# Performance work log

Hardware: AMD Instinct MI355X
Metric: run time of the kernel (lower is better)

The kernel has to match this reference:

```python
"""One inference step (DEPTH layers) of a hybrid decoder: parallel RWKV-7 time mixing and LFM2-style gated short convolution branches, merged by per-channel sigmoid gates, then a causal ConvFFN (SwiGLU with a width-3 causal depthwise convolution after the up-projection). Pre-RMSNorm, plain residual adds, one final RMSNorm. 16 learned meta tokens are prepended to prompt sequences and dropped from y_prompt.

Inputs:
  x_prompt (BATCH, SEQ, D_MODEL), x_sample (DEC_BATCH, DEC_SEQ, D_MODEL)
  state_wkv      (DEPTH, DEC_BATCH, N_HEADS, HEAD_SIZE, HEAD_SIZE)  RWKV-7 matrix state [value i, key j]
  state_shift    (DEPTH, DEC_BATCH, RWKV_PROJ)     last projected RWKV row (token shift)
  state_sc_conv  (DEPTH, DEC_BATCH, CONV_W-1, D_CONV)  last 2 rows of C*(W_in x)
  state_ffn_conv (DEPTH, DEC_BATCH, CONV_W-1, 2*D_FF)  last 2 up-projected FFN rows
  then weights.
Output tuple:
  (y_prompt (BATCH, SEQ, D_MODEL), y_sample (DEC_BATCH, DEC_SEQ, D_MODEL),
   wkv_prompt (DEPTH, BATCH, N_HEADS, HEAD_SIZE, HEAD_SIZE), wkv_sample (DEPTH, DEC_BATCH, ...),
   shift_prompt (DEPTH, BATCH, RWKV_PROJ), shift_sample (DEPTH, DEC_BATCH, RWKV_PROJ),
   sc_prompt (DEPTH, BATCH, CONV_W-1, D_CONV), sc_sample (DEPTH, DEC_BATCH, CONV_W-1, D_CONV),
   ffn_prompt (DEPTH, BATCH, CONV_W-1, 2*D_FF), ffn_sample (DEPTH, DEC_BATCH, CONV_W-1, 2*D_FF))
"""
import jax, jax.numpy as jnp
from jax import lax

D_MODEL = 1024
BATCH = 8
SEQ = 2048
DEPTH = 1
DEC_BATCH = 128
DEC_SEQ = 4

N_META = 16
D_RWKV = D_MODEL
HEAD_SIZE = 64
N_HEADS = D_RWKV // HEAD_SIZE
D_DECAY_LORA = 64
D_AAA_LORA = 64
D_GATE_LORA = 160
D_CONV = D_MODEL
CONV_W = 3
D_FF = 2816
RWKV_PROJ = 3 * D_RWKV + D_DECAY_LORA + D_AAA_LORA + D_GATE_LORA
SC_PROJ = 3 * D_CONV
GATE_PROJ = 2 * D_MODEL
P_TOTAL = RWKV_PROJ + SC_PROJ + GATE_PROJ
RMS_EPS = 1e-6
GN_EPS = 64e-5


RWKV_SPLITS = [D_RWKV, 2 * D_RWKV, 3 * D_RWKV, 3 * D_RWKV + D_DECAY_LORA,
               3 * D_RWKV + D_DECAY_LORA + D_AAA_LORA]


def rms_norm(x, g):
    xf = x.astype(jnp.float32)
    y = xf * lax.rsqrt(jnp.mean(xf * xf, axis=-1, keepdims=True) + RMS_EPS)
    return (y * g.astype(jnp.float32)).astype(x.dtype)


def causal_dwconv(u, buf, w):
    T = u.shape[1]
    full = jnp.concatenate([buf.astype(u.dtype), u], axis=1)
    out = full[:, 0:T] * w[0]
    for i in range(1, CONV_W):
        out = out + full[:, i:i + T] * w[i]
    return out, full[:, -(CONV_W - 1):]


def wkv7_scan(S0, r, w, k, v, a, b):
    def step(S, inp):
        r_t, w_t, k_t, v_t, a_t, b_t = inp
        sa = jnp.einsum('bhij,bhj->bhi', S, a_t)
        S = (S * w_t[:, :, None, :] + sa[..., None] * b_t[:, :, None, :]
             + v_t[..., None] * k_t[:, :, None, :])
        y = jnp.einsum('bhij,bhj->bhi', S, r_t)
        return S, y
    seq = tuple(jnp.moveaxis(t, 1, 0) for t in (r, w, k, v, a, b))
    S, ys = lax.scan(step, S0, seq)
    return jnp.moveaxis(ys, 0, 1), S


def hybrid_layer(x, s_wkv, s_shift, s_sc, s_ffn, norm1_g, w_in, b_gate, mu_shift, w0,
                 w_decay_up, a0, w_aaa_up, w_gate_up, k_k, k_a, r_k, lnx_g, lnx_b,
                 w_branch_rwkv, w_branch_sc, conv_sc, w_out, norm2_g, w_up, conv_ffn, w_down):
    Bsz, T, _ = x.shape
    xn = rms_norm(x, norm1_g)
    p = xn @ w_in
    p_rwkv = p[..., :RWKV_PROJ]
    p_sc = p[..., RWKV_PROJ:RWKV_PROJ + SC_PROJ]
    p_gate = p[..., RWKV_PROJ + SC_PROJ:] + b_gate

    prev = jnp.concatenate([s_shift[:, None].astype(p.dtype), p_rwkv[:, :-1]], axis=1)
    xs = p_rwkv + (prev - p_rwkv) * mu_shift
    new_shift = p_rwkv[:, -1]
    r, k, v, xw, xa, xg = jnp.split(xs, RWKV_SPLITS, axis=-1)
    w = -jax.nn.softplus(-(w0 + jnp.tanh(xw) @ w_decay_up)) - 0.5
    a = jax.nn.sigmoid(a0 + xa @ w_aaa_up)
    g = jax.nn.sigmoid(xg) @ w_gate_up
    kk = (k * k_k).reshape(Bsz, T, N_HEADS, HEAD_SIZE).astype(jnp.float32)
    kk = kk / jnp.maximum(jnp.linalg.norm(kk, axis=-1, keepdims=True), 1e-12)
    k = k * (1 + (a - 1) * k_a)
    heads = lambda t: t.reshape(Bsz, T, N_HEADS, HEAD_SIZE).astype(jnp.float32)
    r_h, k_h, v_h, a_h = heads(r), heads(k), heads(v), heads(a)
    decay = jnp.exp(-jnp.exp(heads(w)))
    y, S = wkv7_scan(s_wkv.astype(jnp.float32), r_h, decay, k_h, v_h, -kk, kk * a_h)
    mu = jnp.mean(y, axis=-1, keepdims=True)
    var = jnp.mean(jnp.square(y - mu), axis=-1, keepdims=True)
    yn = ((y - mu) * lax.rsqrt(var + GN_EPS)).reshape(Bsz, T, D_RWKV)
    yn = yn * lnx_g.astype(jnp.float32) + lnx_b.astype(jnp.float32)
    bonus = jnp.sum(r_h * k_h * r_k.astype(jnp.float32), axis=-1, keepdims=True) * v_h
    o_a = ((yn + bonus.reshape(Bsz, T, D_RWKV)).astype(x.dtype) * g) @ w_branch_rwkv

    h, Bg, Cg = jnp.split(p_sc, 3, axis=-1)
    conv_out, new_sc = causal_dwconv(Cg * h, s_sc, conv_sc)
    o_b = (Bg * conv_out) @ w_branch_sc

    ga, gb = jnp.split(jax.nn.sigmoid(p_gate), 2, axis=-1)
    x = x + (ga * o_a + gb * o_b) @ w_out

    xn2 = rms_norm(x, norm2_g)
    up = xn2 @ w_up
    upc, new_ffn = causal_dwconv(up, s_ffn, conv_ffn)
    gate, val = jnp.split(upc, 2, axis=-1)
    x = x + (jax.nn.silu(gate) * val) @ w_down
    return x, S.astype(s_wkv.dtype), new_shift, new_sc, new_ffn


def trunk(x, s_wkv, s_shift, s_sc, s_ffn, layer_params, final_norm_g):
    new_wkv, new_shift, new_sc, new_ffn = [], [], [], []
    for l in range(DEPTH):
        x, a, b, c, d = hybrid_layer(x, s_wkv[l], s_shift[l], s_sc[l], s_ffn[l],
                                     *[prm[l] for prm in layer_params])
        new_wkv.append(a); new_shift.append(b); new_sc.append(c); new_ffn.append(d)
    y = rms_norm(x, final_norm_g)
    return y, jnp.stack(new_wkv), jnp.stack(new_shift), jnp.stack(new_sc), jnp.stack(new_ffn)


def setup_inputs(seed: int = 0) -> dict:
    key = jax.random.key(seed)
    ks = iter(jax.random.split(key, 40))
    nrm = lambda shape, s: jax.random.normal(next(ks), shape, jnp.float32) * s
    L = DEPTH
    return {
        "x_prompt": nrm((BATCH, SEQ, D_MODEL), 1.0),
        "x_sample": nrm((DEC_BATCH, DEC_SEQ, D_MODEL), 1.0),
        "state_wkv": nrm((L, DEC_BATCH, N_HEADS, HEAD_SIZE, HEAD_SIZE), 0.1),
        "state_shift": nrm((L, DEC_BATCH, RWKV_PROJ), 1.0),
        "state_sc_conv": nrm((L, DEC_BATCH, CONV_W - 1, D_CONV), 1.0),
        "state_ffn_conv": nrm((L, DEC_BATCH, CONV_W - 1, 2 * D_FF), 1.0),
        "meta_tokens": nrm((N_META, D_MODEL), 1.0),
        "norm1_g": 1.0 + nrm((L, D_MODEL), 0.02),
        "w_in": nrm((L, D_MODEL, P_TOTAL), D_MODEL ** -0.5),
        "b_gate": nrm((L, GATE_PROJ), 0.02),
        "mu_shift": jax.random.uniform(next(ks), (L, RWKV_PROJ), jnp.float32),
        "w0": nrm((L, D_RWKV), 0.5) - 0.5,
        "w_decay_up": nrm((L, D_DECAY_LORA, D_RWKV), 0.1 * D_DECAY_LORA ** -0.5),
        "a0": nrm((L, D_RWKV), 0.1),
        "w_aaa_up": nrm((L, D_AAA_LORA, D_RWKV), 0.1 * D_AAA_LORA ** -0.5),
        "w_gate_up": nrm((L, D_GATE_LORA, D_RWKV), D_GATE_LORA ** -0.5),
        "k_k": 0.85 + nrm((L, D_RWKV), 0.02),
        "k_a": 1.0 + nrm((L, D_RWKV), 0.02),
        "r_k": nrm((L, N_HEADS, HEAD_SIZE), 0.1),
        "lnx_g": 1.0 + nrm((L, D_RWKV), 0.02),
        "lnx_b": nrm((L, D_RWKV), 0.02),
        "w_branch_rwkv": nrm((L, D_RWKV, D_MODEL), D_RWKV ** -0.5),
        "w_branch_sc": nrm((L, D_CONV, D_MODEL), D_CONV ** -0.5),
        "conv_sc": nrm((L, CONV_W, D_CONV), CONV_W ** -0.5),
        "w_out": nrm((L, D_MODEL, D_MODEL), 0.5 * D_MODEL ** -0.5),
        "norm2_g": 1.0 + nrm((L, D_MODEL), 0.02),
        "w_up": nrm((L, D_MODEL, 2 * D_FF), D_MODEL ** -0.5),
        "conv_ffn": nrm((L, CONV_W, 2 * D_FF), CONV_W ** -0.5),
        "w_down": nrm((L, D_FF, D_MODEL), 0.5 * D_FF ** -0.5),
        "final_norm_g": 1.0 + nrm((D_MODEL,), 0.02),
    }


def reference(x_prompt, x_sample, state_wkv, state_shift, state_sc_conv, state_ffn_conv,
              meta_tokens, norm1_g, w_in, b_gate, mu_shift, w0, w_decay_up, a0, w_aaa_up,
              w_gate_up, k_k, k_a, r_k, lnx_g, lnx_b, w_branch_rwkv, w_branch_sc, conv_sc,
              w_out, norm2_g, w_up, conv_ffn, w_down, final_norm_g):
    layer_params = (norm1_g, w_in, b_gate, mu_shift, w0, w_decay_up, a0, w_aaa_up, w_gate_up,
                    k_k, k_a, r_k, lnx_g, lnx_b, w_branch_rwkv, w_branch_sc, conv_sc, w_out,
                    norm2_g, w_up, conv_ffn, w_down)
    dt = x_prompt.dtype
    Bp = x_prompt.shape[0]
    meta = jnp.broadcast_to(meta_tokens.astype(dt)[None], (Bp, N_META, D_MODEL))
    xp = jnp.concatenate([meta, x_prompt], axis=1)
    z_wkv = jnp.zeros((DEPTH, Bp, N_HEADS, HEAD_SIZE, HEAD_SIZE), dt)
    z_shift = jnp.zeros((DEPTH, Bp, RWKV_PROJ), dt)
    z_sc = jnp.zeros((DEPTH, Bp, CONV_W - 1, D_CONV), dt)
    z_ffn = jnp.zeros((DEPTH, Bp, CONV_W - 1, 2 * D_FF), dt)
    yp, wkv_p, shift_p, sc_p, ffn_p = trunk(xp, z_wkv, z_shift, z_sc, z_ffn, layer_params, final_norm_g)
    y_prompt = yp[:, N_META:]
    y_sample, wkv_s, shift_s, sc_s, ffn_s = trunk(x_sample, state_wkv, state_shift, state_sc_conv,
                                                  state_ffn_conv, layer_params, final_norm_g)
    return (y_prompt, y_sample, wkv_p, wkv_s, shift_p, shift_s, sc_p, sc_s, ffn_p, ffn_s)
```

## Files before the change

### kernel.hip

```cpp
#include <hip/hip_runtime.h>
#include <hip/hip_cooperative_groups.h>
#include <stdint.h>
#include <stdio.h>
namespace cg = cooperative_groups;

#ifndef N_LAUNCH_MODE
#define N_LAUNCH_MODE 1
#endif

typedef _Float16 h16;
typedef _Float16 h16x8 __attribute__((ext_vector_type(8)));
typedef _Float16 h16x4 __attribute__((ext_vector_type(4)));
typedef float f32x16 __attribute__((ext_vector_type(16)));
typedef float f32x4 __attribute__((ext_vector_type(4)));
typedef float f32x2 __attribute__((ext_vector_type(2)));

#define FI __device__ __forceinline__

constexpr int DM = 1024;
constexpr int MTOK = 17024;
constexpr int TPR = 2064;
constexpr int NPTOK = 16512;
constexpr int RWP = 3360;
constexpr int PTOT = 8480;
// ... 502 lines not shown
    const f32x4 u = *(const f32x4*)sp, w = *(const f32x4*)(sp + 64);
    S0a = f32x2{u.x, u.y}; S0b = f32x2{u.z, u.w}; S1a = f32x2{w.x, w.y}; S1b = f32x2{w.z, w.w};
  } else { S0a = f32x2{0.f, 0.f}; S0b = S0a; S1a = S0a; S1b = S0a; }
  const f32x4 kkc = *(const f32x4*)(p.in[I_KK] + chp), kac = *(const f32x4*)(p.in[I_KA] + chp), rkc = *(const f32x4*)(p.in[I_RK] + chp);
  float* RKo = (float*)(p.ws + WS_RK);
  const int nch = (T + 15) >> 4;
  h16x2* YPbase = (h16x2*)(sm + 11264);
  h16x4 Apr, Apk, Apv, Apd, Apa, Ape, Bpr, Bpk, Bpv, Bpd, Bpa, Bpe, Cpr, Cpk, Cpv, Cpd, Cpa, Cpe;
#define SC_LOAD(P, T0) do { int mp = (T0) + rp; if (mp > T - 1) mp = T - 1; const size_t mm = (size_t)(mseq + mp); \
    const h16* pp = PB + mm * 3072 + chp; P##pr = *(const h16x4*)pp; P##pk = *(const h16x4*)(pp + 1024); P##pv = *(const h16x4*)(pp + 2048); \
    P##pd = *(const h16x4*)(DA + mm * DM + chp); P##pa = *(const h16x4*)(AA + mm * DM + chp); \
    P##pe = *(const h16x4*)(DA + (mm - (rp > 0 ? 1 : 0)) * DM + chp); } while (0)
#define SC_PREP(P, BUF, T0) do { float* bb = sm + (BUF) * 5632; \
    const f32x4 r4 = {(float)P##pr[0], (float)P##pr[1], (float)P##pr[2], (float)P##pr[3]}; \
    const f32x4 k4 = {(float)P##pk[0], (float)P##pk[1], (float)P##pk[2], (float)P##pk[3]}; \
    const f32x4 v4 = {(float)P##pv[0], (float)P##pv[1], (float)P##pv[2], (float)P##pv[3]}; \
    const f32x4 lam = {(float)P##pd[0], (float)P##pd[1], (float)P##pd[2], (float)P##pd[3]}; \
    f32x4 lam1 = {(float)P##pe[0], (float)P##pe[1], (float)P##pe[2], (float)P##pe[3]}; \
    if (rp == 0) lam1 = f32x4{1.f, 1.f, 1.f, 1.f}; \
    const f32x4 linv = f32x4{__builtin_amdgcn_rcpf(lam.x), __builtin_amdgcn_rcpf(lam.y), __builtin_amdgcn_rcpf(lam.z), __builtin_amdgcn_rcpf(lam.w)}; \
    const f32x4 a4 = {(float)P##pa[0], (float)P##pa[1], (float)P##pa[2], (float)P##pa[3]}; \
    const f32x4 kkv = k4 * kkc; \
    const float ss = row16_sum(kkv.x * kkv.x + kkv.y * kkv.y + kkv.z * kkv.z + kkv.w * kkv.w); \
    const f32x4 kk = kkv * __builtin_amdgcn_rcpf(fmaxf(__builtin_amdgcn_sqrtf(ss), 1e-12f)); \
    const int o = rp * 64 + cb * 4; \
      \
    const f32x4 kp_ = k4 * (1.f + (a4 - 1.f) * kac); \
    { const f32x4 rk4_ = r4 * kp_ * rkc; const float rks_ = row16_sum((rk4_.x + rk4_.y) + (rk4_.z + rk4_.w)); \
      if (half == 0 && cb == 0 && (T0) + rp < T) RKo[(size_t)(mseq + (T0) + rp) * 16 + head] = rks_; } \
    *(f32x4*)(bb + o) = r4 * lam; *(f32x4*)(bb + 1024 + o) = lam; *(f32x4*)(bb + 2048 + o) = kp_ * linv; \
    if ((cb >> 3) == half) *(f32x4*)(bb + 5120 + rp * 32 + (cb & 7) * 4) = v4;     \
    *(f32x4*)(bb + 3072 + o) = -kk * lam1; *(f32x4*)(bb + 4096 + o) = kk * a4 * linv; } while (0)
#define ST_LOAD(X, TT) do { const float* q_ = bb + (TT) * 64 + cb * 4; \
    X##a = *(const f32x4*)(q_ + 3072); X##b = *(const f32x4*)(q_ + 4096); \
    X##k = *(const f32x4*)(q_ + 2048); X##r = *(const f32x4*)q_; X##v = *(const f32x2*)(bb + 5120 + (TT) * 32 + rp * 2); } while (0)
#define LO(v) f32x2{(v).x, (v).y}
#define HI(v) f32x2{(v).z, (v).w}
#define ST_COMP(X, TT) do { \
    f32x2 s0_ = S0a * LO(X##a), s1_ = S1a * LO(X##a); s0_ = S0b * HI(X##a) + s0_; s1_ = S1b * HI(X##a) + s1_; \
    const f32x2 v0_ = {X##v.x, X##v.x}, v1_ = {X##v.y, X##v.y}; \
    const f32x2 u0a_ = LO(X##k) * v0_ + S0a, u0b_ = HI(X##k) * v0_ + S0b; \
    const f32x2 u1a_ = LO(X##k) * v1_ + S1a, u1b_ = HI(X##k) * v1_ + S1b; \
    const float sa0_ = row16_sum(s0_.x + s0_.y), sa1_ = row16_sum(s1_.x + s1_.y); \
    const f32x2 q0_ = {sa0_, sa0_}, q1_ = {sa1_, sa1_}; \
    S0a = LO(X##b) * q0_ + u0a_; S0b = HI(X##b) * q0_ + u0b_; S1a = LO(X##b) * q1_ + u1a_; S1b = HI(X##b) * q1_ + u1b_; \
    f32x2 y0_ = S0a * LO(X##r), y1_ = S1a * LO(X##r); y0_ = S0b * HI(X##r) + y0_; y1_ = S1b * HI(X##r) + y1_; \
    { h16x2 yp_; yp_[0] = (h16)(y0_.x + y0_.y); yp_[1] = (h16)(y1_.x + y1_.y); YP[(TT) * 256 + tid] = yp_; } } while (0)
#define SC_BODY(c, LSET, PSET) do { \
    const int t0 = (c) * 16; \
    const int nt = (T - t0) < 16 ? (T - t0) : 16;       \
    const float* bb = sm + ((c) & 1) * 5632; \
    h16x2* YP = YPbase + ((c) & 1) * 4096; \
    if ((c) + 3 < nch) SC_LOAD(LSET, t0 + 48); \
    if ((c) > 0) SC_YRED((c) - 1, 16); \
    { \
      f32x4 Aa, Ab, Ak, Ar; f32x2 Av; \
      f32x4 Ba, Bb, Bk, Br; f32x2 Bv; \
      ST_LOAD(A, 0); \
      for (int tt = 0; tt < nt; tt += 2) { \
        ST_LOAD(B, tt + 1); \
        ST_COMP(A, tt); \
        const int tn = tt + 2 < nt ? tt + 2 : tt; \
        ST_LOAD(A, tn); \
        ST_COMP(B, tt + 1); \
      } \
    } \
    {   \
      const f32x4 ll_ = *(const f32x4*)(bb + 1024 + (nt - 1) * 64 + cb * 4); \
      S0a = S0a * LO(ll_); S0b = S0b * HI(ll_); S1a = S1a * LO(ll_); S1b = S1b * HI(ll_); } \
    if ((c) + 1 < nch) SC_PREP(PSET, ((c) + 1) & 1, t0 + 16);     \
    __syncthreads(); } while (0)
#define SC_YRED(CC, NT) do { if (rp < (NT)) { \
      const uint4* q_ = (const uint4*)(YPbase + ((CC) & 1) * 4096 + rp * 256 + cb * 16); \
      float a0_ = 0.f, a1_ = 0.f; \
      _Pragma("unroll") for (int e_ = 0; e_ < 4; ++e_) { \
        const uint4 w_ = q_[e_]; \
        const h16x2 p0_ = __builtin_bit_cast(h16x2, w_.x), p1_ = __builtin_bit_cast(h16x2, w_.y), p2_ = __builtin_bit_cast(h16x2, w_.z), p3_ = __builtin_bit_cast(h16x2, w_.w); \
        a0_ += ((float)p0_[0] + (float)p1_[0]) + ((float)p2_[0] + (float)p3_[0]); \
        a1_ += ((float)p0_[1] + (float)p1_[1]) + ((float)p2_[1] + (float)p3_[1]); \
      } \
      h16x2 yh; yh[0] = (h16)a0_; yh[1] = (h16)a1_; \
      *(h16x2*)(yrow(p, mseq + (CC) * 16 + rp) + head * 64 + half * 32 + cb * 2) = yh; } } while (0)
  SC_LOAD(A, 0);
  if (nch > 1) { SC_LOAD(B, 16); SC_LOAD(C, 32); }
  SC_PREP(A, 0, 0);
  __syncthreads();
  for (int c = 0; c < nch; c += 3) {
    SC_BODY(c, A, B);
    if (c + 1 < nch) SC_BODY(c + 1, B, C);
    if (c + 2 < nch) SC_BODY(c + 2, C, A);
  }
#undef SC_BODY
  SC_YRED(nch - 1, T - (nch - 1) * 16);
#undef SC_YRED
  {
    float* op = p.out + O_WKV + ((size_t)seq * 16 + head) * 4096 + row0 * 64 + cb * 4;
    *(f32x4*)op = f32x4{S0a.x, S0a.y, S0b.x, S0b.y}; *(f32x4*)(op + 64) = f32x4{S1a.x, S1a.y, S1b.x, S1b.y};
  }
  __syncthreads();
#undef SC_LOAD
#undef SC_PREP
#undef ST_LOAD
#undef ST_COMP
#undef LO
#undef HI
}

FI void phase3(const Params& p, char* lds) {
  float* sm = (float*)lds;
  const int G = gridDim.x, b = blockIdx.x;
  for (int u = b; u < 256; u += G) scan_unit(p, sm, u >> 5, (u >> 1) & 15, u & 1);
  if (G > 256) {
    if (b >= 256) {
      for (int u = b - 256; u < 4096; u += G - 256) scan_unit(p, sm, 8 + (u >> 5), (u >> 1) & 15, u & 1);
      for (int it = 2144 + (b - 256); it < 5024; it += G - 256) transpose_item(p, sm, it);
    }
  }
  else {
    for (int u = b; u < 4096; u += G) scan_unit(p, sm, 8 + (u >> 5), (u >> 1) & 15, u & 1);
    for (int it = 2144 + b; it < 5024; it += G) transpose_item(p, sm, it);
  }
}

FI void phase3b(const Params& p, char* lds) {
  const int tid = threadIdx.x;
  const h16* LA = (const h16*)(p.ws + WS_E);
  const h16* PB = (const h16*)(p.ws + WS_B);
  h16* AZ = (h16*)(p.ws + WS_D);
  const float* RK = (const float*)(p.ws + WS_RK);
  h16* TG = (h16*)lds;
  const int c8 = (tid & 15) * 8, r0 = tid >> 4;
  for (int it = blockIdx.x; it < 8 * NMT; it += gridDim.x) {
    const int j = it / NMT, mt = it - j * NMT;
    const int mbase = mt * 128, n0 = j * 128;
    {
      f32x4 acc[4][4];
      zero_acc(acc);
      mainloop(acc, LA + 128, LAW, mbase, (const h16*)(p.ws + WS_WLG) + (size_t)n0 * 192, 192, 192, lds);
      stage16(acc, TG);
    }
    __syncthreads();
    const int ch = n0 + c8;
    const F8 lg = ld32(p.in[I_LNG] + ch), lb = ld32(p.in[I_LNB] + ch);
#pragma unroll 1
    for (int i = 0; i < 8; ++i) {
      const int row = r0 + 16 * i, m = mbase + row;
      const F8 y = ld16(yrow(p, m) + ch);
      const F8 v = ld16(PB + (size_t)m * 3072 + 2048 + ch);
      const F8 g = ld16(TG + row * 128 + c8);
      const float rk = RK[(size_t)m * 16 + (ch >> 6)];
      const f32x4 ys = y.a + y.b;
      const float mean = row8_sum((ys.x + ys.y) + (ys.z + ys.w)) * (1.f / 64.f);
      F8 d; d.a = y.a - mean; d.b = y.b - mean;
      const f32x4 d2 = d.a * d.a + d.b * d.b;
      const float var = row8_sum((d2.x + d2.y) + (d2.z + d2.w)) * (1.f / 64.f);
      const float rs = rsqrtf(var + 64e-5f);
      F8 z;
      z.a = (d.a * rs * lg.a + lb.a + v.a * rk) * g.a;
      z.b = (d.b * rs * lg.b + lb.b + v.b * rk) * g.b;
      st16(AZ + (size_t)m * DM + ch, z);
    }
    __syncthreads();
  }
}

FI void phase4(const Params& p, char* lds) {
  const int tid = threadIdx.x;
  const h16* XN = (const h16*)(p.ws + WS_A);
  const h16* ZA = (const h16*)(p.ws + WS_D);
  const h16* ZB = (const h16*)(p.ws + WS_C);
  const h16* WinT = (const h16*)(p.ws + WS_WIN);
  const h16* WA = (const h16*)(p.ws + WS_WA);
  const h16* WB = (const h16*)(p.ws + WS_WB);
  h16* MG = (h16*)(p.ws + WS_B);
  h16* G2 = (h16*)(p.ws + WS_B + OUT_Y_BYTES);
  h16* T0 = (h16*)lds; h16* T1 = T0 + 16384;
  const int c8 = (tid & 15) * 8, r0 = tid >> 4;
  for (int it = blockIdx.x; it < 8 * NMT; it += gridDim.x) {
    const int j = it / NMT, mt = it - j * NMT;
    const int mbase = mt * 128, n0 = j * 128, n = n0 + c8;
    {
      f32x4 acc[4][4], acc2[4][4];
      zero_acc(acc); zero_acc(acc2);
      mainloop2(acc, acc2, XN, DM, mbase, WinT + (size_t)(6528 + n0) * DM, WinT + (size_t)(7552 + n0) * DM, DM, DM, lds);
      stage16(acc, T0); stage16(acc2, T1);
    }
    __syncthreads();
    {
      const F8 ba = ld32(p.in[I_BG] + n), bb = ld32(p.in[I_BG] + 1024 + n);
#pragma unroll 1
      for (int i = 0; i < 8; ++i) {
        const int row = r0 + 16 * i; const size_t o = (size_t)(mbase + row) * DM + n;
        const F8 a = ld16(T0 + row * 128 + c8), b = ld16(T1 + row * 128 + c8);
        const f32x4 xa = a.a + ba.a, xb = a.b + ba.b, ya = b.a + bb.a, yb = b.b + bb.b;
        F8 ga, gb;
        ga.a = f32x4{sigm(xa.x), sigm(xa.y), sigm(xa.z), sigm(xa.w)}; ga.b = f32x4{sigm(xb.x), sigm(xb.y), sigm(xb.z), sigm(xb.w)};
        gb.a = f32x4{sigm(ya.x), sigm(ya.y), sigm(ya.z), sigm(ya.w)}; gb.b = f32x4{sigm(yb.x), sigm(yb.y), sigm(yb.z), sigm(yb.w)};
        st16(MG + o, ga); st16(G2 + o, gb);
      }
    }
    __syncthreads();
  }
  for (int it = blockIdx.x; it < 8 * NMT; it += gridDim.x) {
    const int j = it / NMT, mt = it - j * NMT;
    const int mbase = mt * 128, n0 = j * 128, n = n0 + c8;
    {
      uint32_t pk[4][4][2];
#pragma unroll 1
      for (int pass = 0; pass < 2; ++pass) {
        f32x4 acc[4][4];
        zero_acc(acc);
        mainloop(acc, pass == 0 ? ZA : ZB, DM, mbase, (pass == 0 ? WA : WB) + (size_t)n0 * DM, DM, DM, lds);
        if (pass == 0) pack_acc(acc, pk);
        else { stage16_pk(pk, T0); stage16(acc, T1); }
      }
    }
    __syncthreads();
#pragma unroll 1
    for (int i = 0; i < 8; ++i) {
      const int row = r0 + 16 * i; const size_t o = (size_t)(mbase + row) * DM + n;
      const h16x8 oa = *(const h16x8*)(T0 + row * 128 + c8), ob = *(const h16x8*)(T1 + row * 128 + c8);
      const h16x8 ga = *(const h16x8*)(MG + o), gb = *(const h16x8*)(G2 + o);
      *(h16x8*)(MG + o) = ga * oa + gb * ob;
    }
    __syncthreads();
  }
}

FI void phase5(const Params& p, char* lds) {
  const int tid = threadIdx.x, lane = tid & 63, wave = tid >> 6, wr = wave >> 1, wc = wave & 1;
  const h16* MG = (const h16*)(p.ws + WS_B);
  const h16* WO = (const h16*)(p.ws + WS_WO);
  h16* X1 = (h16*)(p.ws + WS_A);
  for (int it = blockIdx.x; it < 8 * NMT; it += gridDim.x) {
    const int j = it / NMT, mt = it - j * NMT;
    const int mbase = mt * 128, n0 = j * 128;
    f32x4 acc[4][4];
    zero_acc(acc);
    mainloop(acc, MG, DM, mbase, WO + (size_t)n0 * DM, DM, DM, lds);
    stage_acc(acc, (float*)lds);
    __syncthreads();
    {
      const float* T = (const float*)lds;
      const int c8 = (tid & 15) * 8, r0 = tid >> 4, n = n0 + c8;
#pragma unroll 1
      for (int i = 0; i < 8; ++i) {
        const int row = r0 + 16 * i, m = mbase + row;
        const F8 a = ld32(T + row * 128 + c8), x = ld32(xrow(p, m) + n);
        F8 o; o.a = x.a + a.a; o.b = x.b + a.b;
        st16(X1 + (size_t)m * DM + n, o);
      }
    }
    __syncthreads();
  }
}

FI void phase7(const Params& p, char* lds) {
  const int tid = threadIdx.x;
  const h16* XN2 = (const h16*)(p.ws + WS_D);
  const h16* WUP = (const h16*)(p.ws + WS_WUP);
  h16* HH = (h16*)(p.ws + WS_B);
  h16* TG = (h16*)lds; h16* TV = TG + 16384;
  const int c8 = (tid & 15) * 8, r0 = tid >> 4;
  for (int it = blockIdx.x; it < 22 * NMT_H; it += gridDim.x) {
    const int j = it / NMT_H, mt = it - j * NMT_H;
    const int mbase = mt * 126 - 2, n0 = j * 128;
    {
      f32x4 acc[4][4], acc2[4][4];
      zero_acc(acc); zero_acc(acc2);
      mainloop2(acc, acc2, XN2, DM, mbase, WUP + (size_t)n0 * DM, WUP + (size_t)(DFF + n0) * DM, DM, DM, lds);
      stage16(acc, TG); stage16(acc2, TV);
    }
    __syncthreads();
    const int cgc = n0 + c8, cvc = DFF + n0 + c8;
    const float* cw = p.in[I_CFFN];
    const h16x8 g0 = cvth(ld32(cw + cgc)), g1 = cvth(ld32(cw + 5632 + cgc)), g2 = cvth(ld32(cw + 11264 + cgc));
    const h16x8 v0 = cvth(ld32(cw + cvc)), v1 = cvth(ld32(cw + 5632 + cvc)), v2 = cvth(ld32(cw + 11264 + cvc));
#pragma unroll 1
    for (int i = 0; i < 8; ++i) {
      const int row = r0 + 16 * i, m = mbase + row;
      if (row < 2 || m >= MTOK) continue;
      const Tok k = tokinfo(m);
      const h16x8 gc = *(const h16x8*)(TG + row * 128 + c8), vc = *(const h16x8*)(TV + row * 128 + c8);
      h16x8 gp1, gp2, vp1, vp2;
      const float* st = p.in[I_SFFN] + (size_t)(k.seq - 8) * 11264;
      conv_prev16(TG, row, c8, k, st + cgc, 5632, gp1, gp2);
      conv_prev16(TV, row, c8, k, st + cvc, 5632, vp1, vp2);
      const h16x8 cgh = g0 * gp2 + g1 * gp1 + g2 * gc;
      const h16x8 cvh = v0 * vp2 + v1 * vp1 + v2 * vc;
      const F8 cg_ = cvtf(cgh);
      F8 sl;
      sl.a = f32x4{cg_.a.x * sigm(cg_.a.x), cg_.a.y * sigm(cg_.a.y), cg_.a.z * sigm(cg_.a.z), cg_.a.w * sigm(cg_.a.w)};
      sl.b = f32x4{cg_.b.x * sigm(cg_.b.x), cg_.b.y * sigm(cg_.b.y), cg_.b.z * sigm(cg_.b.z), cg_.b.w * sigm(cg_.b.w)};
      *(h16x8*)(HH + (size_t)m * DFF + n0 + c8) = cvth(sl) * cvh;
      if (k.t >= k.T - 2) {
        float* fo = p.out + O_FFN + (size_t)k.seq * 11264 + (k.t - (k.T - 2)) * 5632;
        st32(fo + cgc, cvtf(gc)); st32(fo + cvc, cvtf(vc));
      }
    }
    __syncthreads();
  }
}

FI void phase8(const Params& p, char* lds) {
  const int tid = threadIdx.x, lane = tid & 63, wave = tid >> 6, wr = wave >> 1, wc = wave & 1;
  const h16* HH = (const h16*)(p.ws + WS_B);
  const h16* WDN = (const h16*)(p.ws + WS_WDN);
  h16* X1 = (h16*)(p.ws + WS_A);
  for (int it = blockIdx.x; it < 8 * NMT; it += gridDim.x) {
    const int j = it / NMT, mt = it - j * NMT;
    const int mbase = mt * 128, n0 = j * 128;
    f32x4 acc[4][4];
    zero_acc(acc);
    mainloop(acc, HH, DFF, mbase, WDN + (size_t)n0 * DFF, DFF, DFF, lds);
    stage_acc(acc, (float*)lds);
    __syncthreads();
    {
      const float* T = (const float*)lds;
      const int c8 = (tid & 15) * 8, r0 = tid >> 4, n = n0 + c8;
#pragma unroll 1
      for (int i = 0; i < 8; ++i) {
        const int row = r0 + 16 * i, m = mbase + row;
        h16* q = X1 + (size_t)m * DM + n;
        const F8 a = ld32(T + row * 128 + c8), x = ld16(q);
        F8 o; o.a = x.a + a.a; o.b = x.b + a.b;
        st16(q, o);
      }
    }
    __syncthreads();
  }
}

constexpr int NPHASE = 11;

#define XB_TMO      128
#define XB_XCNT(j)  (256  + 64 * (j))
#define XB_XSUB(j)  (1280 + 64 * (j))
#define XB_XGEN(j)  (2304 + 64 * (j))
#define XB_TOP      3328
#define XB_TOPGEN   3392
#define XCD_BAR_WORDS 3456
#define XB_SPIN_CAP (1u << 18)
FI unsigned xb_ld(unsigned* p)              { return __hip_atomic_load(p, __ATOMIC_RELAXED, __HIP_MEMORY_SCOPE_AGENT); }
FI unsigned xb_add(unsigned* p, unsigned v) { return __hip_atomic_fetch_add(p, v, __ATOMIC_RELAXED, __HIP_MEMORY_SCOPE_AGENT); }
FI unsigned xb_xcc_id() { return (unsigned)__builtin_amdgcn_s_getreg((3 << 11) | 20) & 0xFu; }
#define XB_SPIN(cond, bar) do { unsigned _sp = 0; while (cond) { __builtin_amdgcn_s_sleep(1); \
    if ((++_sp & 255u) == 0u) { if (xb_ld(&(bar)[XB_TMO])) break; if (_sp > XB_SPIN_CAP) { atomicAdd(&(bar)[XB_TMO], 1u); break; } } } } while (0)
struct XcdBarrier { unsigned* bar; unsigned x; volatile unsigned* st; };
FI XcdBarrier xcd_barrier_post(unsigned* bar, volatile unsigned* st) {
  XcdBarrier b; b.bar = bar; b.x = xb_xcc_id(); b.st = st;
  if (threadIdx.x == 0) (void)xb_add(&bar[XB_XCNT(b.x)], 1u);
  return b;
}
FI void xcd_barrier_complete(unsigned* bar, unsigned x, unsigned& nloc, unsigned& nx) {
  const unsigned G = gridDim.x * gridDim.y * gridDim.z;
  unsigned sum, cnt, mine, sp = 0u;
  for (;;) {
    sum = 0u; cnt = 0u; mine = 0u;
#pragma unroll
    for (unsigned j = 0; j < 16; ++j) { const unsigned c = xb_ld(&bar[XB_XCNT(j)]); sum += c; cnt += (c > 0u) ? 1u : 0u; mine = (j == x) ? c : mine; }
    if (sum == G) break;
    __builtin_amdgcn_s_sleep(1);
    if ((++sp & 255u) == 0u) { if (xb_ld(&bar[XB_TMO])) break; if (sp > XB_SPIN_CAP) { atomicAdd(&bar[XB_TMO], 1u); break; } }
  }
  nloc = mine > 0u ? mine : 1u; nx = cnt > 0u ? cnt : 1u;
}
FI void xcd_barrier(const XcdBarrier& b) {
  asm volatile("s_waitcnt vmcnt(0)" ::: "memory");
  __syncthreads();
  if (threadIdx.x == 0) {
    unsigned* bar = b.bar;
    __builtin_amdgcn_s_waitcnt(0);
    unsigned nloc = b.st[0], nx = b.st[1];
    if (nloc == 0u) { xcd_barrier_complete(bar, b.x, nloc, nx); b.st[0] = nloc; b.st[1] = nx; }
    const unsigned old = xb_add(&bar[XB_XSUB(b.x)], 1u);
    const unsigned gen = old / nloc;
    if (old + 1u == (gen + 1u) * nloc) {
      __builtin_amdgcn_fence(__ATOMIC_RELEASE, "agent");
      asm volatile("s_waitcnt vmcnt(0)" ::: "memory");
      const unsigned og = xb_add(&bar[XB_TOP], 1u);
      const unsigned tg = og / nx;
      if (og + 1u == (tg + 1u) * nx) xb_add(&bar[XB_TOPGEN], 1u);
      else XB_SPIN(xb_ld(&bar[XB_TOPGEN]) == tg, bar);
      __builtin_amdgcn_fence(__ATOMIC_ACQUIRE, "agent");
      xb_add(&bar[XB_XGEN(b.x)], 1u);
      asm volatile("s_waitcnt vmcnt(0)" ::: "memory");
    } else {
      XB_SPIN(xb_ld(&bar[XB_XGEN(b.x)]) == gen, bar);
      __builtin_amdgcn_fence(__ATOMIC_ACQUIRE, "agent");
      asm volatile("s_waitcnt vmcnt(0)" ::: "memory");
    }
  }
  __syncthreads();
}

template <int PH> FI void run_phase(const Params& p, char* lds) {
  if (PH == 0) phase0(p, lds);
  if (PH == 1) phase1(p, lds);
  if (PH == 2) phaseA(p, lds);
  if (PH == 3) phase3(p, lds);
  if (PH == 4) phase3b(p, lds);
  if (PH == 5) phase4(p, lds);
  if (PH == 6) phase5(p, lds);
  if (PH == 7) rms_rows(p, 1, (const float*)(p.ws + WS_A), p.in[I_N2G], (h16*)(p.ws + WS_D), blockIdx.x * 4 + (threadIdx.x >> 6), gridDim.x * 4);
  if (PH == 8) phase7(p, lds);
  if (PH == 9) phase8(p, lds);
  if (PH == 10) rms_rows(p, 2, (const float*)(p.ws + WS_A), p.in[I_FNG], nullptr, blockIdx.x * 4 + (threadIdx.x >> 6), gridDim.x * 4);
}

template <int PH> __global__ void __launch_bounds__(256, 1) mega_one(Params p) {
  __shared__ __attribute__((aligned(16))) char lds[77824 + 16];
  run_phase<PH>(p, lds);
}

#if N_LAUNCH_MODE == 1
__global__ void __launch_bounds__(256, 2) mega(Params p) {
  __shared__ __attribute__((aligned(16))) char lds[77824 + 16];
  volatile unsigned* st = (volatile unsigned*)(lds + 77824);
  if (threadIdx.x < 4) st[threadIdx.x] = 0u;
  __syncthreads();
  if (p.ph_lo < 0) cg::this_grid().sync();
  XcdBarrier xb = xcd_barrier_post((unsigned*)(p.ws + WS_END), st);
  run_phase<0>(p, lds); xcd_barrier(xb);
  run_phase<1>(p, lds); xcd_barrier(xb);
  run_phase<2>(p, lds); xcd_barrier(xb);
  run_phase<3>(p, lds); xcd_barrier(xb);
  run_phase<4>(p, lds); xcd_barrier(xb);
  run_phase<5>(p, lds); xcd_barrier(xb);
  run_phase<6>(p, lds); xcd_barrier(xb);
  run_phase<7>(p, lds); xcd_barrier(xb);
  run_phase<8>(p, lds); xcd_barrier(xb);
  run_phase<9>(p, lds); xcd_barrier(xb);
  run_phase<10>(p, lds);
}
#endif

extern "C" void kernel_launch(void* const* d_in, const int* in_sizes, int n_in, void* d_out, int out_size,
                              void* d_ws, size_t ws_size, hipStream_t stream) {
  static int grid = 0;
  if (!grid) {
    int dev = 0, cus = 0, per_cu = 0;
    (void)hipGetDevice(&dev);
    (void)hipDeviceGetAttribute(&cus, hipDeviceAttributeMultiprocessorCount, dev);
#if N_LAUNCH_MODE == 1
    (void)hipOccupancyMaxActiveBlocksPerMultiprocessor(&per_cu, mega, 256, 0);
#else
    per_cu = 2;
#endif
    if (per_cu < 1) per_cu = 1;
    if (per_cu > 2) per_cu = 2;
    grid = cus * per_cu;
    if (ws_size < WS_RK + 1179648) fprintf(stderr, "workspace too small: %zu < %zu\n", ws_size, (size_t)WS_END);
  }
  Params p{};
  for (int i = 0; i < 30; ++i) p.in[i] = (const float*)d_in[i];
  p.out = (float*)d_out;
  p.ws = (char*)d_ws;
#if N_LAUNCH_MODE == 1
  p.ph_lo = 0; p.ph_hi = NPHASE;
  (void)hipMemsetAsync((char*)d_ws + WS_END, 0, XCD_BAR_WORDS * 4, stream);
  void* args[] = {&p};
  hipError_t e = hipLaunchCooperativeKernel((void*)mega, dim3(grid), dim3(256), args, 0, stream);
  if (e != hipSuccess) fprintf(stderr, "cooperative launch failed: %s (grid %d)\n", hipGetErrorString(e), grid);
#else
  p.ph_lo = 0; p.ph_hi = NPHASE;
  hipLaunchKernelGGL(mega_one<0>, dim3(grid), dim3(256), 0, stream, p);
  hipLaunchKernelGGL(mega_one<1>, dim3(grid), dim3(256), 0, stream, p);
  hipLaunchKernelGGL(mega_one<2>, dim3(grid), dim3(256), 0, stream, p);
  hipLaunchKernelGGL(mega_one<3>, dim3(grid), dim3(256), 0, stream, p);
  hipLaunchKernelGGL(mega_one<4>, dim3(grid), dim3(256), 0, stream, p);
  hipLaunchKernelGGL(mega_one<5>, dim3(grid), dim3(256), 0, stream, p);
  hipLaunchKernelGGL(mega_one<6>, dim3(grid), dim3(256), 0, stream, p);
  hipLaunchKernelGGL(mega_one<7>, dim3(grid), dim3(256), 0, stream, p);
  hipLaunchKernelGGL(mega_one<8>, dim3(grid), dim3(256), 0, stream, p);
  hipLaunchKernelGGL(mega_one<9>, dim3(grid), dim3(256), 0, stream, p);
  hipLaunchKernelGGL(mega_one<10>, dim3(grid), dim3(256), 0, stream, p);
#endif
}
```

Baseline: 1.499 ms.

## Compute two 128-column down-projection tiles per block sharing A loads

The down-projection phase now processes 128x256 output tiles via a dual-accumulator mainloop, so each A tile of the FFN hidden activations is loaded once for two weight tiles. The work that does not divide evenly across the grid falls back to single 128x128 tiles to keep load balance. Accumulators are staged to LDS as fp16 instead of fp32, halving staging space so both tiles fit. This roughly doubles accumulator register use, which may lower occupancy, and fp16 staging adds a rounding step before the residual add.

New measurement: 1.494 ms. No clear change (-0.3%).

```diff
diff --git a/kernel.hip b/kernel.hip
--- a/kernel.hip
+++ b/kernel.hip
@@ -828,31 +828,51 @@
   }
 }
 
+FI void phase8_epi(h16* X1, const h16* T, int mbase, int n0) {
+  const int tid = threadIdx.x, c8 = (tid & 15) * 8, r0 = tid >> 4, n = n0 + c8;
+#pragma unroll 1
+  for (int i = 0; i < 8; ++i) {
+    const int row = r0 + 16 * i, m = mbase + row;
+    h16* q = X1 + (size_t)m * DM + n;
+    const F8 a = ld16(T + row * 128 + c8), x = ld16(q);
+    F8 o; o.a = x.a + a.a; o.b = x.b + a.b;
+    st16(q, o);
+  }
+}
 FI void phase8(const Params& p, char* lds) {
-  const int tid = threadIdx.x, lane = tid & 63, wave = tid >> 6, wr = wave >> 1, wc = wave & 1;
   const h16* HH = (const h16*)(p.ws + WS_B);
   const h16* WDN = (const h16*)(p.ws + WS_WDN);
   h16* X1 = (h16*)(p.ws + WS_A);
-  for (int it = blockIdx.x; it < 8 * NMT; it += gridDim.x) {
-    const int j = it / NMT, mt = it - j * NMT;
-    const int mbase = mt * 128, n0 = j * 128;
-    f32x4 acc[4][4];
-    zero_acc(acc);
-    mainloop(acc, HH, DFF, mbase, WDN + (size_t)n0 * DFF, DFF, DFF, lds);
-    stage_acc(acc, (float*)lds);
-    __syncthreads();
+  h16* T0 = (h16*)lds; h16* T1 = T0 + 16384;
+  const int G = gridDim.x, NP = 4 * NMT;
+  const int nfull = (NP / G) * G;
+  for (int it = blockIdx.x; it < nfull; it += G) {
+    const int jp = it / NMT, mt = it - jp * NMT;
+    const int mbase = mt * 128, n0 = jp * 256;
     {
-      const float* T = (const float*)lds;
-      const int c8 = (tid & 15) * 8, r0 = tid >> 4, n = n0 + c8;
-#pragma unroll 1
-      for (int i = 0; i < 8; ++i) {
-        const int row = r0 + 16 * i, m = mbase + row;
-        h16* q = X1 + (size_t)m * DM + n;
-        const F8 a = ld32(T + row * 128 + c8), x = ld16(q);
-        F8 o; o.a = x.a + a.a; o.b = x.b + a.b;
-        st16(q, o);
-      }
-    }
+      f32x4 acc[4][4], acc2[4][4];
+      zero_acc(acc); zero_acc(acc2);
+      mainloop2(acc, acc2, HH, DFF, mbase, WDN + (size_t)n0 * DFF, WDN + (size_t)(n0 + 128) * DFF, DFF, DFF, lds);
+      stage16(acc, T0); stage16(acc2, T1);
+    }
+    __syncthreads();
+    phase8_epi(X1, T0, mbase, n0);
+    phase8_epi(X1, T1, mbase, n0 + 128);
+    __syncthreads();
+  }
+  const int nrest = (NP - nfull) * 2;
+  for (int w = blockIdx.x; w < nrest; w += G) {
+    const int it = nfull + (w >> 1);
+    const int jp = it / NMT, mt = it - jp * NMT;
+    const int mbase = mt * 128, n0 = jp * 256 + (w & 1) * 128;
+    {
+      f32x4 acc[4][4];
+      zero_acc(acc);
+      mainloop(acc, HH, DFF, mbase, WDN + (size_t)n0 * DFF, DFF, DFF, lds);
+      stage16(acc, T0);
+    }
+    __syncthreads();
+    phase8_epi(X1, T0, mbase, n0);
     __syncthreads();
   }
 }
```
